# Kernel tuning notes

Measured on AMD Instinct MI355X. Metric: run time of the kernel, lower is better.

Reference implementation:

```python
"""Hybrid decoder layer with parallel head groups (Hymba-style integration).

One layer, causal at every position:
  h   = RMSNorm(x)
  P   = h @ W_in                         single combined projection, columns partitioned:
        [ pool channels (1024) | q (8x128) | k (8x128) | v (8x128) ]
  A   = multi-scale causal pooling mixer on the pool channels (4 groups, windows 2/4/8/16,
        trailing mean minus token, per-group linear map, per-channel scale)
  B   = dilated sliding-window attention, 8 heads, patterns (128,1),(512,4),(2048,16),
        keys gathered by stride, ALiBi penalty, branches merged by softmax denominators
  x   = x + concat(RMSNorm(A), RMSNorm(B)) @ W_out
  x   = x + relu(RMSNorm(x) @ W_up)^2 @ W_down
  out = RMSNorm(x)
Input x: (BATCH, SEQ, D_MODEL) float32. Output: (BATCH, SEQ, D_MODEL).
"""
import jax, jax.numpy as jnp
from jax import lax

D_MODEL = 2048
BATCH = 2
SEQ = 16384
DEPTH = 1

MIX_WIDTH = D_MODEL
POOL_WIDTH = MIX_WIDTH // 2
POOL_WINDOWS = (2, 4, 8, 16)
POOL_GROUP = POOL_WIDTH // len(POOL_WINDOWS)
ATTN_WIDTH = MIX_WIDTH - POOL_WIDTH
HEAD_DIM = 128
N_HEADS = ATTN_WIDTH // HEAD_DIM
DILATED_PATTERNS = ((128, 1), (512, 4), (2048, 16))
MAX_WINDOW = max(w for w, _ in DILATED_PATTERNS)
Q_BLOCK = 128
IN_WIDTH = POOL_WIDTH + 3 * ATTN_WIDTH
D_FF = 4 * D_MODEL
NORM_EPS = 1e-6


def rmsnorm(x, g):
    xf = x.astype(jnp.float32)
    y = xf * lax.rsqrt(jnp.mean(xf * xf, axis=-1, keepdims=True) + NORM_EPS)
    return (y * g.astype(jnp.float32)).astype(x.dtype)


def alibi_slopes():
    return 2.0 ** (-8.0 * jnp.arange(1, N_HEADS + 1, dtype=jnp.float32) / N_HEADS)


def pool_mixer(u, pool_w, pool_scale):
    B, S, _ = u.shape
    uf = u.astype(jnp.float32)
    cs = jnp.cumsum(uf, axis=1)
    pos = jnp.arange(1, S + 1, dtype=jnp.float32)[None, :, None]
    diffs = []
    for g, w in enumerate(POOL_WINDOWS):
        c = cs[..., g * POOL_GROUP:(g + 1) * POOL_GROUP]
        trailing = c - jnp.pad(c, ((0, 0), (w, 0), (0, 0)))[:, :S]
        mean = trailing / jnp.minimum(pos, float(w))
        diffs.append(mean - uf[..., g * POOL_GROUP:(g + 1) * POOL_GROUP])
    d = jnp.stack(diffs, axis=2).astype(u.dtype)
    y = jnp.einsum('bsgc,gcf->bsgf', d, pool_w).reshape(B, S, POOL_WIDTH)
    return y * pool_scale


def dilated_attention(q, k, v, slopes):
    B, S, H, Dh = q.shape
    scale = Dh ** -0.5
    kp = jnp.pad(k, ((0, 0), (MAX_WINDOW, 0), (0, 0), (0, 0)))
    vp = jnp.pad(v, ((0, 0), (MAX_WINDOW, 0), (0, 0), (0, 0)))
    qi = jnp.arange(Q_BLOCK)

    def block(b0):
        qb = lax.dynamic_slice_in_dim(q, b0, Q_BLOCK, axis=1).astype(jnp.float32) * scale
        kwin = lax.dynamic_slice_in_dim(kp, b0, Q_BLOCK + MAX_WINDOW, axis=1)
        vwin = lax.dynamic_slice_in_dim(vp, b0, Q_BLOCK + MAX_WINDOW, axis=1)
        ms, dens, nums = [], [], []
        for window, dil in DILATED_PATTERNS:
            dist = jnp.arange(window // dil + 1) * dil
            idx = qi[:, None] + MAX_WINDOW - dist[None, :]
            valid = (b0 + qi)[:, None] >= dist[None, :]
            kg = jnp.take(kwin, idx, axis=1).astype(jnp.float32)
            vg = jnp.take(vwin, idx, axis=1).astype(jnp.float32)
            s = jnp.einsum('bqhd,bqjhd->bqhj', qb, kg)
            s = s - slopes[:, None] * dist.astype(jnp.float32)[None, :]
            s = jnp.where(valid[None, :, None, :], s, -jnp.inf)
            m = jnp.max(s, axis=-1)
            p = jnp.exp(s - m[..., None])
            ms.append(m)
            dens.append(jnp.sum(p, axis=-1))
            nums.append(jnp.einsum('bqhj,bqjhd->bqhd', p, vg))
        m_all = jnp.stack(ms)
        w = jnp.exp(m_all - jnp.max(m_all, axis=0))
        den = jnp.sum(w * jnp.stack(dens), axis=0)
        num = jnp.sum(w[..., None] * jnp.stack(nums), axis=0)
        return num / den[..., None]

    starts = jnp.arange(S // Q_BLOCK) * Q_BLOCK
    out = lax.map(block, starts)
    return out.transpose(1, 0, 2, 3, 4).reshape(B, S, H * Dh).astype(q.dtype)


def setup_inputs(seed: int = 0) -> dict:
    key = jax.random.key(seed)
    ks = jax.random.split(key, 12)
    f32 = jnp.float32
    x = jax.random.normal(ks[0], (BATCH, SEQ, D_MODEL), f32)
    norm_mix_g = 1.0 + 0.05 * jax.random.normal(ks[1], (DEPTH, D_MODEL), f32)
    w_in = jax.random.normal(ks[2], (DEPTH, D_MODEL, IN_WIDTH), f32) * D_MODEL ** -0.5
    pool_w = jax.random.normal(ks[3], (DEPTH, len(POOL_WINDOWS), POOL_GROUP, POOL_GROUP), f32) * POOL_GROUP ** -0.5
    pool_scale = 1.0 + 0.1 * jax.random.normal(ks[4], (DEPTH, POOL_WIDTH), f32)
    pool_out_norm_g = 1.0 + 0.05 * jax.random.normal(ks[5], (DEPTH, POOL_WIDTH), f32)
    attn_out_norm_g = 1.0 + 0.05 * jax.random.normal(ks[6], (DEPTH, ATTN_WIDTH), f32)
    w_out = jax.random.normal(ks[7], (DEPTH, MIX_WIDTH, D_MODEL), f32) * MIX_WIDTH ** -0.5
    norm_mlp_g = 1.0 + 0.05 * jax.random.normal(ks[8], (DEPTH, D_MODEL), f32)
    w_up = jax.random.normal(ks[9], (DEPTH, D_MODEL, D_FF), f32) * D_MODEL ** -0.5
    w_down = jax.random.normal(ks[10], (DEPTH, D_FF, D_MODEL), f32) * D_FF ** -0.5
    norm_final_g = 1.0 + 0.05 * jax.random.normal(ks[11], (D_MODEL,), f32)
    return {"x": x, "norm_mix_g": norm_mix_g, "w_in": w_in, "pool_w": pool_w,
            "pool_scale": pool_scale, "pool_out_norm_g": pool_out_norm_g,
            "attn_out_norm_g": attn_out_norm_g, "w_out": w_out, "norm_mlp_g": norm_mlp_g,
            "w_up": w_up, "w_down": w_down, "norm_final_g": norm_final_g}


def reference(x, norm_mix_g, w_in, pool_w, pool_scale, pool_out_norm_g, attn_out_norm_g,
              w_out, norm_mlp_g, w_up, w_down, norm_final_g):
    B, S, _ = x.shape
    slopes = alibi_slopes()
    for l in range(DEPTH):
        h = rmsnorm(x, norm_mix_g[l])
        proj = h @ w_in[l]
        u = proj[..., :POOL_WIDTH]
        qkv = proj[..., POOL_WIDTH:].reshape(B, S, 3, N_HEADS, HEAD_DIM)
        y_pool = rmsnorm(pool_mixer(u, pool_w[l], pool_scale[l]), pool_out_norm_g[l])
        y_attn = rmsnorm(dilated_attention(qkv[:, :, 0], qkv[:, :, 1], qkv[:, :, 2], slopes),
                         attn_out_norm_g[l])
        x = x + jnp.concatenate([y_pool, y_attn], axis=-1) @ w_out[l]
        h = rmsnorm(x, norm_mlp_g[l])
        x = x + jnp.square(jax.nn.relu(h @ w_up[l])) @ w_down[l]
    return rmsnorm(x, norm_final_g)
```

## Files before the change

### kernel.hip

```cpp
#include <hip/hip_runtime.h>
#include <hip/hip_cooperative_groups.h>
#include <cstdio>
#include <cstdint>
#include <cmath>
namespace cg = cooperative_groups;
namespace pg8 {
#define PG8_LAS __attribute__((address_space(3)))
typedef unsigned short bf16_t;
typedef short bf16x8 __attribute__((ext_vector_type(8)));
typedef float f32x4 __attribute__((ext_vector_type(4)));
typedef unsigned u32x4 __attribute__((ext_vector_type(4)));
constexpr int BM = 256, BK = 64, HALF = 128, HTB = HALF * BK * 2  , STAGE_BYTES = 8 * HTB, NXCD = 8, WGM = 8;

__host__ __device__ __forceinline__ int lds_byte(int r, int c) { const int st = (r >> 4) * 2 + (c >> 5), rr = r & 15, cc = c & 31, ob = rr * 64 + cc * 2; return st * 1024 + (ob ^ (((ob >> 9) & 1) << 5)); }
__host__ __device__ __forceinline__ void stage_rc(int b, int& R, int& C) { const int st = b / 1024, sb = b % 1024, swz = sb ^ (((sb >> 9) & 1) << 5); R = (st >> 1) * 16 + swz / 64; C = (st & 1) * 32 + (swz % 64) / 2; }
__host__ __device__ __forceinline__ int perm32(int rho) { const int n = rho >> 4, i = rho & 15; return 8 * (i >> 2) + 4 * n + (i & 3); }

struct Unit { int pm, pn; };
struct Gemm { const bf16_t* A; const bf16_t* Bt; int M, N, K; };

struct StaticOrder {
    int nM, nN, nwg, G, c;
    __host__ __device__ void init(int M, int N, int G_, int c_) { nM = M / BM; nN = N / BM; nwg = nM * nN; G = G_; c = c_; }
    __host__ __device__ bool next(int i, Unit& u) const {
// ... 221 lines not shown
constexpr int BATCH = 2, SEQ = 16384, DM = 2048, M = BATCH * SEQ;
constexpr int POOLW = 1024, ATTW = 1024, NHEAD = 8, HD = 128, INW = 4096, DFF = 8192;
constexpr int PP = INW + 136;
constexpr float EPS = 1e-6f;
constexpr float QSCALE = 0.08838834764831845f * 1.4426950408889634f;
constexpr float LOG2E = 1.4426950408889634f;
constexpr int NWAVES = 8, NTHREADS = 512;

constexpr size_t MiB = 1u << 20;
constexpr size_t WS_BAR = 16384;
constexpr size_t WS_SSQ = 1 * MiB;
constexpr size_t WS_WCAT = 2 * MiB;
constexpr size_t WS_WOUT = 18 * MiB;
constexpr size_t WS_WUP = 26 * MiB;
constexpr size_t WS_WDN = 58 * MiB;
constexpr size_t WS_XN = 96 * MiB;
constexpr size_t WS_PROJ = 224 * MiB;
constexpr size_t WS_CAT = 496 * MiB;
constexpr size_t WS_OPART = 624 * MiB;
constexpr size_t WS_ML = 816 * MiB;
constexpr size_t WS_H = 224 * MiB;
constexpr size_t WS_END = 822 * MiB;
static_assert(WS_PROJ + (size_t)M * PP * 2 <= WS_CAT, "proj fits");

constexpr int RING_BYTES = 131072;
constexpr int LDS_BYTES = 147456;

#define LAS __attribute__((address_space(3)))
typedef unsigned short bf16;
typedef unsigned v4u __attribute__((ext_vector_type(4)));
typedef unsigned v2u __attribute__((ext_vector_type(2)));
typedef float f32x4 __attribute__((ext_vector_type(4)));
typedef float f32x2 __attribute__((ext_vector_type(2)));
typedef float f32x16 __attribute__((ext_vector_type(16)));
typedef short bf16x8 __attribute__((ext_vector_type(8)));
typedef short s16x4 __attribute__((ext_vector_type(4)));

__device__ __forceinline__ unsigned f2bf(float f) { unsigned u = __builtin_bit_cast(unsigned, f); return (u + 0x7fffu + ((u >> 16) & 1u)) >> 16; }
__device__ __forceinline__ unsigned pk2(float lo, float hi) { return f2bf(lo) | (f2bf(hi) << 16); }
__device__ __forceinline__ float bflo(unsigned w) { return __builtin_bit_cast(float, w << 16); }
__device__ __forceinline__ float bfhi(unsigned w) { return __builtin_bit_cast(float, w & 0xffff0000u); }
__device__ __forceinline__ float wave_sum(float v) {
#pragma unroll
    for (int o = 1; o < 64; o <<= 1) v += __shfl_xor(v, o);
    return v;
}

__device__ __forceinline__ void p0_transpose_item(const float* W, int ldw, int K, int N, bf16* WT, int row_off, int nscale, float sc, const float* kscale, LAS float* scr, int item, int lane) {
    const int nblk = N / 32, kb = item / nblk, nb = item % nblk, k0 = 64 * kb, n0 = 32 * nb;
    const float s = (n0 < nscale) ? sc : 1.0f;
    f32x4 wv[8];
#pragma unroll
    for (int i = 0; i < 8; ++i) wv[i] = *(const f32x4*)(W + (size_t)(k0 + 8 * i + (lane >> 3)) * ldw + n0 + 4 * (lane & 7));
#pragma unroll
    for (int i = 0; i < 8; ++i) { const float sk = kscale ? s * kscale[k0 + 8 * i + (lane >> 3)] : s; LAS float* d = scr + (8 * i + (lane >> 3)) * 33 + 4 * (lane & 7); d[0] = wv[i].x * sk; d[1] = wv[i].y * sk; d[2] = wv[i].z * sk; d[3] = wv[i].w * sk; }
    asm volatile("s_waitcnt lgkmcnt(0)" ::: "memory");
    const int c = lane & 7;
#pragma unroll
    for (int j = 0; j < 4; ++j) { const int n = (lane >> 3) + 8 * j; const LAS float* sp = scr + (8 * c) * 33 + n;
        v4u o; o.x = pk2(sp[0 * 33], sp[1 * 33]); o.y = pk2(sp[2 * 33], sp[3 * 33]); o.z = pk2(sp[4 * 33], sp[5 * 33]); o.w = pk2(sp[6 * 33], sp[7 * 33]);
        *(v4u*)(WT + (size_t)(row_off + n0 + n) * K + k0 + 8 * c) = o; }
    asm volatile("s_waitcnt lgkmcnt(0)" ::: "memory");
}
template <bool BF> __device__ __forceinline__ void rms_row(const float* xrow, const float* g, void* orow, int lane) {
    const f32x4* xr = (const f32x4*)xrow + lane; const f32x4* gr = (const f32x4*)g + lane;
    f32x4 v[8]; float s = 0.f;
#pragma unroll
    for (int j = 0; j < 8; ++j) { v[j] = xr[64 * j]; s += (v[j].x * v[j].x + v[j].y * v[j].y) + (v[j].z * v[j].z + v[j].w * v[j].w); }
    const float rstd = 1.0f / sqrtf(wave_sum(s) * (1.0f / DM) + EPS);
#pragma unroll
    for (int j = 0; j < 8; ++j) { const f32x4 gg = gr[64 * j]; const f32x4 o = v[j] * rstd * gg;
        if (BF) { v2u w; w.x = pk2(o.x, o.y); w.y = pk2(o.z, o.w); ((v2u*)orow)[64 * j + lane] = w; }
        else ((f32x4*)orow)[64 * j + lane] = o; }
}

constexpr int TILE_B = 8192;
constexpr int WAVE_LDS = 2 * TILE_B;
__device__ __forceinline__ int crow(int r, int hi) { return (r & 3) + 8 * (r >> 2) + 4 * hi; }
__device__ __forceinline__ int swz16(int row) { return ((row & 3) << 2) | ((row >> 2) & 3); }
__device__ __forceinline__ s16x4 vtr(const LAS char* p) { typedef short v4i16_t __attribute__((ext_vector_type(4))); return __builtin_bit_cast(s16x4, __builtin_amdgcn_ds_read_tr16_b64_v4i16((LAS v4i16_t*)p)); }
__device__ __forceinline__ unsigned cvtpk(float lo, float hi) { unsigned r; asm("v_cvt_pk_bf16_f32 %0, %1, %2" : "=v"(r) : "v"(lo), "v"(hi)); return r; }

constexpr int ATT_P = 3, ATT_R = 4, ATT_STEPS = 36, SLOT_B = 2 * TILE_B, OST_OFF = ATT_R * SLOT_B;
__device__ __forceinline__ void attn_wg_unit(const bf16* __restrict__ proj, bf16* __restrict__ opart, f32x2* __restrict__ ml, int wgu, LAS char* lds, int wave, int lane, const int pv) {
    const int p = wgu >> 8, rem = wgu & 255, bh = rem >> 4, b = bh >> 3, h = bh & 7, blk0 = (rem & 15) * 32;
    const int ls = 2 * p, r = blk0 >> (9 - ls), ib0 = blk0 & ((512 >> ls) - 1);
    const int q = lane & 31, hi = lane >> 5;
    const size_t rowbase = (size_t)b * SEQ + r;
    const float sl = __builtin_amdgcn_exp2f(-(float)(h + 1)) * LOG2E * (float)(1 << ls);
    const float b4 = sl * (float)(4 * hi);
    LAS char* ost = lds + OST_OFF + wave * TILE_B;
    const int lr = lane >> 4, c0 = (lane & 15) ^ (lr << 2);
    const int swzq = swz16(q);
    const int kb = q * 256 + 16 * (hi ^ swzq);
    const int qq = (lane & 15) >> 2, pp = lane & 3, bk = (lane >> 4) & 1;
    const int vb = TILE_B + (4 * hi + qq) * 256 + 8 * (pp & 1) + 16 * ((2 * bk + (pp >> 1)) ^ hi ^ (qq << 2));
    const int ob = q * 256 + 8 * hi + 16 * swzq;
    const size_t rstep = ((size_t)PP * 2) << ls;
    const char* KVu = (const char*)(proj + rowbase * PP + POOLW + ATTW + h * HD) + (size_t)(4 * wave) * rstep;
    const unsigned voff = (unsigned)((((size_t)lr << ls) * PP + (c0 ^ (wave & 3)) * 8) * 2);
    const int kbmax = (512 >> ls) - 1;
#define ATT_DMA(t_) do { int kbi_ = ib0 - 4 + (t_); kbi_ = kbi_ < 0 ? 0 : (kbi_ > kbmax ? kbmax : kbi_); if (pv == 3) kbi_ = 0; const char* ub_ = KVu + (size_t)(kbi_ * 32) * rstep + voff; \
        LAS char* sl_ = lds + ((t_) & (ATT_R - 1)) * SLOT_B + wave * 1024; \
        __builtin_amdgcn_global_load_lds((const unsigned*)ub_, (LAS unsigned*)sl_, 16, 0, 0); \
        __builtin_amdgcn_global_load_lds((const unsigned*)(ub_ + ATTW * 2), (LAS unsigned*)(sl_ + TILE_B), 16, 0, 0); } while (0)
    const char* Qu = (const char*)(proj + rowbase * PP + POOLW + h * HD);
    unsigned voffq[4];
#pragma unroll
    for (int x = 0; x < 4; ++x) voffq[x] = (unsigned)((((size_t)lr << ls) * PP + (c0 ^ x) * 8) * 2);
#define ATT_QDMA(j_) do { const char* uq_ = Qu + (size_t)((ib0 + (j_)) * 32) * rstep; _Pragma("unroll") for (int jj_ = 0; jj_ < 8; ++jj_) \
        __builtin_amdgcn_global_load_lds((const unsigned*)(uq_ + (size_t)(4 * jj_) * rstep + voffq[jj_ & 3]), (LAS unsigned*)(ost + jj_ * 1024), 16, 0, 0); } while (0)
    asm volatile("s_waitcnt lgkmcnt(0)" ::: "memory");
    __builtin_amdgcn_s_barrier();
    asm volatile("" ::: "memory");
    int jcur = wave;
    ATT_QDMA(jcur);
    ATT_DMA(0); ATT_DMA(1); ATT_DMA(2);
    float m = -1e30f, l = 0.f;
    f32x16 o[4];
#pragma unroll
    for (int c = 0; c < 4; ++c)
#pragma unroll
        for (int e = 0; e < 16; ++e) o[c][e] = 0.f;
#define ATT_FINALIZE() do { \
        float lt_; { auto rr_ = __builtin_amdgcn_permlane32_swap(__float_as_uint(l), __float_as_uint(l), false, false); lt_ = __uint_as_float(rr_[0]) + __uint_as_float(rr_[1]); } \
        const float inv_ = 1.0f / lt_; const size_t qrow_ = rowbase + ((size_t)((ib0 + jcur) * 32 + q) << ls); \
        _Pragma("unroll") for (int c = 0; c < 4; ++c) _Pragma("unroll") for (int g4 = 0; g4 < 4; ++g4) { v2u w_; w_.x = cvtpk(o[c][4 * g4] * inv_, o[c][4 * g4 + 1] * inv_); w_.y = cvtpk(o[c][4 * g4 + 2] * inv_, o[c][4 * g4 + 3] * inv_); \
            *(LAS v2u*)(ost + (ob ^ (16 * (4 * c + g4)))) = w_; } \
        asm volatile("s_waitcnt lgkmcnt(0)" ::: "memory"); \
        bf16* Ob_ = opart + ((size_t)p * M + rowbase) * ATTW + h * HD; \
        if (pv == 0) { _Pragma("unroll") for (int j = 0; j < 8; ++j) { const v4u w_ = *(const LAS v4u*)(ost + j * 1024 + lane * 16); \
            *(v4u*)(Ob_ + ((size_t)((ib0 + jcur) * 32 + 4 * j + lr) << ls) * ATTW + (c0 ^ (j & 3)) * 8) = w_; } \
            if (hi == 0) ml[((size_t)p * M + qrow_) * NHEAD + h] = (f32x2){m, lt_}; } \
        asm volatile("s_waitcnt lgkmcnt(0)" ::: "memory"); \
        m = -1e30f; l = 0.f; \
        _Pragma("unroll") for (int c = 0; c < 4; ++c) _Pragma("unroll") for (int e = 0; e < 16; ++e) o[c][e] = 0.f; } while (0)
    for (int t = 0; t < ATT_STEPS; ++t) {
        asm volatile("s_waitcnt vmcnt(4)" ::: "memory");
        __builtin_amdgcn_s_barrier();
        asm volatile("" ::: "memory");
        ATT_DMA(t + ATT_P);
        const int kt = t - jcur;
        if (kt == 5) {
            ATT_FINALIZE();
            jcur += 8;
            if (jcur < 32) ATT_QDMA(jcur);
        } else if (kt >= 0 && kt <= 4 && ib0 - 4 + t >= 0 && pv != 4) {
            const LAS char* slot = lds + (t & (ATT_R - 1)) * SLOT_B;
            f32x16 s;
#pragma unroll
            for (int e = 0; e < 16; ++e) s[e] = 0.f;
#pragma unroll
            for (int ss = 0; ss < 8; ++ss) {
                const bf16x8 kf = *(const LAS bf16x8*)(slot + (kb ^ (32 * ss))), qv = *(const LAS bf16x8*)(ost + (kb ^ (32 * ss)));
                s = __builtin_amdgcn_mfma_f32_32x32x16_bf16(kf, qv, s, 0, 0, 0); }
            s16x4 vr[4][4];
#pragma unroll
            for (int c = 0; c < 2; ++c)
#pragma unroll
                for (int kk = 0; kk < 4; ++kk) vr[c][kk] = vtr(slot + ((vb ^ (16 * ((4 * c) ^ (2 * (kk & 1))))) + 2048 * kk));
            const int dbase = q + 128 - 32 * kt;
            float mx = -INFINITY;
            if (kt == 0 || kt == 4) {
#pragma unroll
                for (int e = 0; e < 16; ++e) { const int dl = dbase - crow(e, hi); float v = __builtin_fmaf(sl, (float)((e & 3) + 8 * (e >> 2)), s[e]); v = (dl < 0 || dl > 128) ? -INFINITY : v; s[e] = v; mx = fmaxf(mx, v); }
            } else {
#pragma unroll
                for (int e = 0; e < 16; ++e) { const float v = __builtin_fmaf(sl, (float)((e & 3) + 8 * (e >> 2)), s[e]); s[e] = v; mx = fmaxf(mx, v); }
            }
            mx += b4;
            { auto rr = __builtin_amdgcn_permlane32_swap(__float_as_uint(mx), __float_as_uint(mx), false, false); mx = fmaxf(__uint_as_float(rr[0]), __uint_as_float(rr[1])); }
            const float sd = sl * (float)dbase;
            const float mc = mx - sd;
            if (__any(mc > m + 8.0f)) {
                const float mn = fmaxf(m, mc), alpha = __builtin_amdgcn_exp2f(m - mn);
                m = mn; l *= alpha;
#pragma unroll
                for (int c = 0; c < 4; ++c)
#pragma unroll
                    for (int e = 0; e < 16; ++e) o[c][e] *= alpha;
            }
            const float sh = m + sd - b4;
            float ps = 0.f;
#pragma unroll
            for (int e = 0; e < 16; ++e) { s[e] = __builtin_amdgcn_exp2f(s[e] - sh); ps += s[e]; }
            l += ps;
            v4u pw0, pw1;
            pw0.x = cvtpk(s[0], s[1]); pw0.y = cvtpk(s[2], s[3]); pw0.z = cvtpk(s[4], s[5]); pw0.w = cvtpk(s[6], s[7]);
            pw1.x = cvtpk(s[8], s[9]); pw1.y = cvtpk(s[10], s[11]); pw1.z = cvtpk(s[12], s[13]); pw1.w = cvtpk(s[14], s[15]);
            const bf16x8 pf0 = __builtin_bit_cast(bf16x8, pw0), pf1 = __builtin_bit_cast(bf16x8, pw1);
#pragma unroll
            for (int c = 2; c < 4; ++c)
#pragma unroll
                for (int kk = 0; kk < 4; ++kk) vr[c][kk] = vtr(slot + ((vb ^ (16 * ((4 * c) ^ (2 * (kk & 1))))) + 2048 * kk));
#pragma unroll
            for (int c = 0; c < 4; ++c) {
                const bf16x8 vf0 = (bf16x8){vr[c][0][0], vr[c][0][1], vr[c][0][2], vr[c][0][3], vr[c][1][0], vr[c][1][1], vr[c][1][2], vr[c][1][3]};
                const bf16x8 vf1 = (bf16x8){vr[c][2][0], vr[c][2][1], vr[c][2][2], vr[c][2][3], vr[c][3][0], vr[c][3][1], vr[c][3][2], vr[c][3][3]};
                o[c] = __builtin_amdgcn_mfma_f32_32x32x16_bf16(vf0, pf0, o[c], 0, 0, 0);
                o[c] = __builtin_amdgcn_mfma_f32_32x32x16_bf16(vf1, pf1, o[c], 0, 0, 0); }
            asm volatile("s_waitcnt lgkmcnt(0)" ::: "memory");
        }
    }
    if (jcur < 32) ATT_FINALIZE();
#undef ATT_FINALIZE
#undef ATT_DMA
#undef ATT_QDMA
}

__device__ __forceinline__ void merge_row(const bf16* __restrict__ proj, const bf16* __restrict__ opart, const f32x2* __restrict__ ml, const float* __restrict__ gp, const float* __restrict__ ga,
                                          bf16* __restrict__ cat, int row, int lane) {
    const int t = row & (SEQ - 1), c0 = lane * 16;
    float y[16];
    {
        const int w = 2 << (lane >> 4), cnt = (t + 1 < w) ? t + 1 : w;
        float acc[16];
#pragma unroll
        for (int j = 0; j < 16; ++j) acc[j] = 0.f;
#pragma unroll
        for (int hb = 0; hb < 2; ++hb) {
            v4u za[8], zb[8];
#pragma unroll
            for (int i = 0; i < 8; ++i) { const int ii = 8 * hb + i; const v4u* zp = (const v4u*)(proj + (size_t)(row - (ii < cnt ? ii : 0)) * PP + c0); za[i] = zp[0]; zb[i] = zp[1]; }
#pragma unroll
            for (int i = 0; i < 8; ++i) {
                const int ii = 8 * hb + i; const v4u a = za[i], b = zb[i]; const float mk = (ii == 0) ? -(float)(cnt - 1) : ((ii < cnt) ? 1.0f : 0.0f);
                float f[16] = {bflo(a.x), bfhi(a.x), bflo(a.y), bfhi(a.y), bflo(a.z), bfhi(a.z), bflo(a.w), bfhi(a.w), bflo(b.x), bfhi(b.x), bflo(b.y), bfhi(b.y), bflo(b.z), bfhi(b.z), bflo(b.w), bfhi(b.w)};
#pragma unroll
                for (int j = 0; j < 16; ++j) acc[j] += mk * f[j];
            }
        }
        const float ic = 1.0f / (float)cnt;
#pragma unroll
        for (int j = 0; j < 16; ++j) y[j] = acc[j] * ic;
    }
    {
        float ss = 0.f;
#pragma unroll
        for (int j = 0; j < 16; ++j) ss += y[j] * y[j];
        const float rstd = 1.0f / sqrtf(wave_sum(ss) * (1.0f / POOLW) + EPS);
        const f32x4* g4 = (const f32x4*)(gp + c0);
        v4u o0, o1; const f32x4 ga0 = g4[0], ga1 = g4[1], ga2 = g4[2], ga3 = g4[3];
        o0.x = pk2(y[0] * rstd * ga0.x, y[1] * rstd * ga0.y); o0.y = pk2(y[2] * rstd * ga0.z, y[3] * rstd * ga0.w);
        o0.z = pk2(y[4] * rstd * ga1.x, y[5] * rstd * ga1.y); o0.w = pk2(y[6] * rstd * ga1.z, y[7] * rstd * ga1.w);
        o1.x = pk2(y[8] * rstd * ga2.x, y[9] * rstd * ga2.y); o1.y = pk2(y[10] * rstd * ga2.z, y[11] * rstd * ga2.w);
        o1.z = pk2(y[12] * rstd * ga3.x, y[13] * rstd * ga3.y); o1.w = pk2(y[14] * rstd * ga3.z, y[15] * rstd * ga3.w);
        v4u* cp = (v4u*)(cat + (size_t)row * DM + c0); cp[0] = o0; cp[1] = o1;
    }
    {
        const int hd = lane >> 3;
        const f32x2 s0 = ml[((size_t)0 * M + row) * NHEAD + hd], s1 = ml[((size_t)1 * M + row) * NHEAD + hd], s2 = ml[((size_t)2 * M + row) * NHEAD + hd];
        const float mx = fmaxf(s0.x, fmaxf(s1.x, s2.x));
        float w0 = __builtin_amdgcn_exp2f(s0.x - mx) * s0.y, w1 = __builtin_amdgcn_exp2f(s1.x - mx) * s1.y, w2 = __builtin_amdgcn_exp2f(s2.x - mx) * s2.y;
        const float iw = 1.0f / (w0 + w1 + w2); w0 *= iw; w1 *= iw; w2 *= iw;
#pragma unroll
        for (int j = 0; j < 16; ++j) y[j] = 0.f;
#pragma unroll
        for (int i = 0; i < 3; ++i) {
            const float wi = i == 0 ? w0 : (i == 1 ? w1 : w2);
            const v4u* op = (const v4u*)(opart + ((size_t)i * M + row) * ATTW + c0);
            const v4u a = op[0], b = op[1];
            float f[16] = {bflo(a.x), bfhi(a.x), bflo(a.y), bfhi(a.y), bflo(a.z), bfhi(a.z), bflo(a.w), bfhi(a.w), bflo(b.x), bfhi(b.x), bflo(b.y), bfhi(b.y), bflo(b.z), bfhi(b.z), bflo(b.w), bfhi(b.w)};
#pragma unroll
            for (int j = 0; j < 16; ++j) y[j] += wi * f[j];
        }
        float ss = 0.f;
#pragma unroll
        for (int j = 0; j < 16; ++j) ss += y[j] * y[j];
        const float rstd = 1.0f / sqrtf(wave_sum(ss) * (1.0f / ATTW) + EPS);
        const f32x4* g4 = (const f32x4*)(ga + c0);
        v4u o0, o1; const f32x4 ga0 = g4[0], ga1 = g4[1], ga2 = g4[2], ga3 = g4[3];
        o0.x = pk2(y[0] * rstd * ga0.x, y[1] * rstd * ga0.y); o0.y = pk2(y[2] * rstd * ga0.z, y[3] * rstd * ga0.w);
        o0.z = pk2(y[4] * rstd * ga1.x, y[5] * rstd * ga1.y); o0.w = pk2(y[6] * rstd * ga1.z, y[7] * rstd * ga1.w);
        o1.x = pk2(y[8] * rstd * ga2.x, y[9] * rstd * ga2.y); o1.y = pk2(y[10] * rstd * ga2.z, y[11] * rstd * ga2.w);
        o1.z = pk2(y[12] * rstd * ga3.x, y[13] * rstd * ga3.y); o1.w = pk2(y[14] * rstd * ga3.z, y[15] * rstd * ga3.w);
        v4u* cp = (v4u*)(cat + (size_t)row * DM + POOLW + c0); cp[0] = o0; cp[1] = o1;
    }
}

#define XB_TMO      128
#define XB_XCNT(j)  (256  + 64 * (j))
#define XB_XSUB(j)  (1280 + 64 * (j))
#define XB_XGEN(j)  (2304 + 64 * (j))
#define XB_TOP      3328
#define XB_TOPGEN   3392
#define XCD_BAR_WORDS 3456
#define XB_SPIN_CAP (1u << 18)

// ... 75 lines not shown
#define REP(k) for (int rep_ = 0; rep_ < ((PROBE_REP) == (k) ? 2 : 1); ++rep_)
struct Args { const float* in[12]; float* out; unsigned char* ws; int ph_lo, ph_hi; };

__global__ void __launch_bounds__(NTHREADS, 2) fwd_mega(Args args) {
    extern __shared__ __attribute__((aligned(16))) unsigned char lds_raw[];
    LAS unsigned char* lds = (LAS unsigned char*)lds_raw;
    const int tid = threadIdx.x, lane = tid & 63, wave = __builtin_amdgcn_readfirstlane(tid >> 6);
    const int G = gridDim.x, bx = blockIdx.x;
    const int gw = bx * NWAVES + wave, NGW = G * NWAVES;
    unsigned char* ws = args.ws;
    const float* x = args.in[0]; const float* g_mix = args.in[1]; const float* w_in = args.in[2]; const float* pool_w = args.in[3]; const float* pool_scale = args.in[4];
    const float* g_pool = args.in[5]; const float* g_attn = args.in[6]; const float* w_out = args.in[7]; const float* g_mlp = args.in[8]; const float* w_up = args.in[9];
    const float* w_down = args.in[10]; const float* g_fin = args.in[11];
    float* out = args.out;
    bf16* WCAT = (bf16*)(ws + WS_WCAT); bf16* WOUT = (bf16*)(ws + WS_WOUT); bf16* WUP = (bf16*)(ws + WS_WUP); bf16* WDN = (bf16*)(ws + WS_WDN);
    bf16* XN = (bf16*)(ws + WS_XN); bf16* PROJ = (bf16*)(ws + WS_PROJ); bf16* CAT = (bf16*)(ws + WS_CAT); bf16* OPART = (bf16*)(ws + WS_OPART);
    f32x2* ML = (f32x2*)(ws + WS_ML); bf16* HB = (bf16*)(ws + WS_H); float* SSQ = (float*)(ws + WS_SSQ);
    const int lo = args.ph_lo, hi = args.ph_hi;
#define IN(k) (lo <= (k) && (k) < hi)
#define SEAM(k) do { if (IN(k) && IN((k) + 1)) { if ((k) == 0) { cg::this_grid().sync(); xbar = xcd_barrier_post((unsigned*)(ws + WS_BAR), (volatile LAS unsigned*)(lds + RING_BYTES + 320)); } else xcd_barrier(xbar); } } while (0)
    XcdBarrier xbar; xbar.bar = (unsigned*)(ws + WS_BAR); xbar.x = 0; xbar.st = (volatile LAS unsigned*)(lds + RING_BYTES + 320);
    if (lo == 0 && hi == N_PHASES) {
        if (bx == 0) for (int i = tid; i < XCD_BAR_WORDS; i += NTHREADS) __hip_atomic_store((unsigned*)(ws + WS_BAR) + i, 0u, __ATOMIC_RELAXED, __HIP_MEMORY_SCOPE_AGENT);
        if (tid < 2) ((volatile LAS unsigned*)(lds + RING_BYTES + 320))[tid] = 0u;
        __syncthreads();
    }

    if (IN(0)) REP(0) {
        const int pv0 = rep_ == 0 ? 0 : PROBE_VAR;
        for (int i = bx * NTHREADS + tid; i < 2 * M; i += G * NTHREADS) SSQ[i] = 0.f;
        if (pv0 == 0 || pv0 == 1)
        {
            LAS float* wt = (LAS float*)lds;
            const int f = tid & 255, kh = tid >> 8;
            for (int tile = bx; tile < 512; tile += G) {
                const int g = tile >> 7, k0 = (tile & 127) * 16;
#pragma unroll
                for (int j = 0; j < 8; ++j) { const int idx = tid + 512 * j, kk = idx >> 8, c = idx & 255; wt[kk * 256 + c] = w_in[(size_t)(k0 + kk) * INW + g * 256 + c]; }
                __syncthreads();
                float acc[8];
#pragma unroll
                for (int kk = 0; kk < 8; ++kk) acc[kk] = 0.f;
                const float* pw = pool_w + (size_t)g * 65536 + f;
                for (int cb = 0; cb < 256; cb += 32) {
                    float pv_[32];
#pragma unroll
                    for (int i = 0; i < 32; ++i) pv_[i] = pw[(cb + i) * 256];
#pragma unroll
                    for (int i = 0; i < 32; i += 4)
#pragma unroll
                        for (int kk = 0; kk < 8; ++kk) { const f32x4 v = *(const LAS f32x4*)(wt + (8 * kh + kk) * 256 + cb + i); acc[kk] += (pv_[i] * v.x + pv_[i + 1] * v.y) + (pv_[i + 2] * v.z + pv_[i + 3] * v.w); }
                }
                const float sc = pool_scale[g * 256 + f];
                v4u o; o.x = pk2(acc[0] * sc, acc[1] * sc); o.y = pk2(acc[2] * sc, acc[3] * sc); o.z = pk2(acc[4] * sc, acc[5] * sc); o.w = pk2(acc[6] * sc, acc[7] * sc);
                *(v4u*)(WCAT + (size_t)(g * 256 + f) * DM + k0 + 8 * kh) = o;
                __syncthreads();
            }
        }
        if (pv0 == 0 || pv0 == 2)
        {
            LAS float* scr = (LAS float*)(lds + wave * 16384);
            constexpr int I_QKV = (DM / 64) * (3 * ATTW / 32), I_O = (DM / 64) * (DM / 32), I_U = (DM / 64) * (DFF / 32), I_D = (DFF / 64) * (DM / 32);
            for (int it = gw; it < I_QKV + I_O + I_U + I_D; it += NGW) {
                int r = it;
                if (r < I_QKV) { p0_transpose_item(w_in + POOLW, INW, DM, 3 * ATTW, WCAT, POOLW, ATTW, QSCALE, nullptr, scr, r, lane); continue; } r -= I_QKV;
                if (r < I_O) { p0_transpose_item(w_out, DM, DM, DM, WOUT, 0, 0, 1.f, nullptr, scr, r, lane); continue; } r -= I_O;
                if (r < I_U) { p0_transpose_item(w_up, DFF, DM, DFF, WUP, 0, 0, 1.f, g_mlp, scr, r, lane); continue; } r -= I_U;
                p0_transpose_item(w_down, DM, DFF, DM, WDN, 0, 0, 1.f, nullptr, scr, r, lane);
            }
        }
        if (pv0 == 0 || pv0 == 3)
        for (int m = gw; m < M; m += NGW) rms_row<true>(x + (size_t)m * DM, g_mix, XN + (size_t)m * DM, lane);
    }
    SEAM(0);
    for (int xs_ = 0; xs_ < PROBE_SYNC; ++xs_) cg::this_grid().sync();
    if (IN(1)) REP(1) {
        __syncthreads();
        pg8::Gemm g{XN, WCAT, M, INW, DM}; pg8::RepOrder<(PROBE_GEMM == 1 ? 2 : 1)> S; S.init(M, INW, G, bx);
        pg8::EpiBf16Act<0> E{PROJ, PP, nullptr, 0.f, 0.f};
        pg8::gemm_phase<pg8::EpiBf16Act<0>, pg8::RepOrder<(PROBE_GEMM == 1 ? 2 : 1)>, PG8_ALIGN, PG8_SP2>(lds, g, S, E);
    }
    SEAM(1);
    if (IN(2)) REP(2) {
        for (int u = bx; u < 768; u += G) attn_wg_unit(PROJ, OPART, ML, u, (LAS char*)lds, wave, lane, rep_ == 0 ? 0 : PROBE_VAR);
        asm volatile("s_waitcnt vmcnt(0)" ::: "memory");
        __syncthreads();
    }
    SEAM(2);
    if (IN(3)) REP(3) {
        for (int m = gw; m < M; m += NGW) merge_row(PROJ, OPART, ML, g_pool, g_attn, CAT, m, lane);
    }
    SEAM(3);
    if (IN(4)) REP(4) {
        __syncthreads();
        pg8::Gemm g{CAT, WOUT, M, DM, DM}; pg8::RepOrder<(PROBE_GEMM == 4 ? 2 : 1)> S; S.init(M, DM, G, bx);
        pg8::EpiResBf16<false> E{x, XN, DM, SSQ};
        pg8::gemm_phase<pg8::EpiResBf16<false>, pg8::RepOrder<(PROBE_GEMM == 4 ? 2 : 1)>, PG8_ALIGN, PG8_SP2>(lds, g, S, E);
    }
    SEAM(4);
    if (IN(6)) REP(6) {
        __syncthreads();
        pg8::Gemm g{XN, WUP, M, DFF, DM}; pg8::RepOrder<(PROBE_GEMM == 6 ? 2 : 1)> S; S.init(M, DFF, G, bx);
        pg8::EpiBf16Act<2> E{HB, DFF, SSQ, 1.0f / DM, EPS};
        pg8::gemm_phase<pg8::EpiBf16Act<2>, pg8::RepOrder<(PROBE_GEMM == 6 ? 2 : 1)>, PG8_ALIGN, PG8_SP2>(lds, g, S, E);
    }
    SEAM(6);
    if (IN(7)) REP(7) {
        __syncthreads();
        pg8::Gemm g{HB, WDN, M, DM, DFF}; pg8::StaticOrder S; S.init(M, DM, G, bx);
        pg8::EpiResBf16<true> E{XN, XN, DM, SSQ + M};
        pg8::gemm_phase<pg8::EpiResBf16<true>, pg8::StaticOrder, PG8_ALIGN, PG8_SP2>(lds, g, S, E);
    }
    SEAM(7);
    if (IN(8)) REP(8) {
        for (int m = gw; m < M; m += NGW) {
            const float rstd = 1.0f / sqrtf(SSQ[M + m] * (1.0f / DM) + EPS);
            const v4u* xr = (const v4u*)(XN + (size_t)m * DM) + lane; const f32x4* gr = (const f32x4*)g_fin + 2 * lane; f32x4* orow = (f32x4*)(out + (size_t)m * DM) + 2 * lane;
            v4u w[4];
#pragma unroll
            for (int j = 0; j < 4; ++j) w[j] = xr[64 * j];
#pragma unroll
            for (int j = 0; j < 4; ++j) { const f32x4 g0 = gr[128 * j], g1 = gr[128 * j + 1];
                orow[128 * j] = (f32x4){bflo(w[j].x) * rstd * g0.x, bfhi(w[j].x) * rstd * g0.y, bflo(w[j].y) * rstd * g0.z, bfhi(w[j].y) * rstd * g0.w};
                orow[128 * j + 1] = (f32x4){bflo(w[j].z) * rstd * g1.x, bfhi(w[j].z) * rstd * g1.y, bflo(w[j].w) * rstd * g1.z, bfhi(w[j].w) * rstd * g1.w}; }
        }
    }
#undef IN
#undef SEAM
}

extern "C" void kernel_launch(void* const* d_in, const int* in_sizes, int n_in, void* d_out, int out_size, void* d_ws, size_t ws_size, hipStream_t stream) {
    static int grid = 0;
    if (grid == 0) {
        if (n_in != 12 || in_sizes[0] != M * DM || out_size != M * DM || ws_size < WS_END) { fprintf(stderr, "kernel_launch: unexpected shapes (n_in %d, in0 %d, out %d, ws %zu); nothing launched\n", n_in, n_in > 0 ? in_sizes[0] : -1, out_size, ws_size); grid = -1; return; }
        int dev = 0, cus = 0, per_cu = 0;
        if (hipGetDevice(&dev) != hipSuccess || hipDeviceGetAttribute(&cus, hipDeviceAttributeMultiprocessorCount, dev) != hipSuccess) { fprintf(stderr, "kernel_launch: device query failed\n"); grid = -1; return; }
        if (hipFuncSetAttribute((const void*)fwd_mega, hipFuncAttributeMaxDynamicSharedMemorySize, LDS_BYTES) != hipSuccess) { fprintf(stderr, "kernel_launch: hipFuncSetAttribute failed\n"); grid = -1; return; }
        if (hipOccupancyMaxActiveBlocksPerMultiprocessor(&per_cu, (const void*)fwd_mega, NTHREADS, LDS_BYTES) != hipSuccess || per_cu < 1) { fprintf(stderr, "kernel_launch: occupancy query gave %d\n", per_cu); per_cu = 1; }
        (void)hipGetLastError();
        grid = cus * per_cu;
    }
    if (grid < 0) return;
    Args a{};
    for (int i = 0; i < 12; ++i) a.in[i] = (const float*)d_in[i];
    a.out = (float*)d_out; a.ws = (unsigned char*)d_ws;
#if MK_N_LAUNCHES == 1
    a.ph_lo = 0; a.ph_hi = N_PHASES;
    void* kargs[] = {&a};
    hipError_t e = hipLaunchCooperativeKernel((const void*)fwd_mega, dim3(grid), dim3(NTHREADS), kargs, LDS_BYTES, stream);
    if (e != hipSuccess) fprintf(stderr, "kernel_launch: cooperative launch failed: %s (grid %d)\n", hipGetErrorString(e), grid);
#else
    for (int ph = 0; ph < N_PHASES; ++ph) {
        a.ph_lo = ph; a.ph_hi = ph + 1;
        hipLaunchKernelGGL(fwd_mega, dim3(grid), dim3(NTHREADS), LDS_BYTES, stream, a);
    }
#endif
}
```

Before: 3.013 ms.

## Unroll attention step loop into per-tile templated stages with tuned vmcnt waits

Restructures the dilated attention inner loop. The runtime-branching step loop becomes an explicitly scheduled sequence of five templated tile calls per query block, so masking is resolved at compile time and the finalize/Q-prefetch slots are laid out statically. The global-load waits are relaxed (vmcnt 21/13/6 instead of a uniform 4), so more DMA stays in flight around the Q reload. The debug probe-variant parameter is also removed. The risk is that a wrong vmcnt count could read LDS before data arrives, and the larger unrolled body raises code size and register pressure.

Result: faster. 2.945 ms (-2.3%).

```diff
diff --git a/kernel.hip b/kernel.hip
--- a/kernel.hip
+++ b/kernel.hip
@@ -327,25 +327,80 @@
 __device__ __forceinline__ unsigned cvtpk(float lo, float hi) { unsigned r; asm("v_cvt_pk_bf16_f32 %0, %1, %2" : "=v"(r) : "v"(lo), "v"(hi)); return r; }
 
 constexpr int ATT_P = 3, ATT_R = 4, ATT_STEPS = 36, SLOT_B = 2 * TILE_B, OST_OFF = ATT_R * SLOT_B;
-__device__ __forceinline__ void attn_wg_unit(const bf16* __restrict__ proj, bf16* __restrict__ opart, f32x2* __restrict__ ml, int wgu, LAS char* lds, int wave, int lane, const int pv) {
+struct AttLane { int q, hi, kb, vb; float sl, b4; };
+template <int KT> __device__ __forceinline__ void attn_tile(const LAS char* slot, const LAS char* ost, const AttLane& L, f32x16 (&o)[4], float& m, float& l) {
+    f32x16 s;
+#pragma unroll
+    for (int e = 0; e < 16; ++e) s[e] = 0.f;
+#pragma unroll
+    for (int ss = 0; ss < 8; ++ss) {
+        const bf16x8 kf = *(const LAS bf16x8*)(slot + (L.kb ^ (32 * ss))), qv = *(const LAS bf16x8*)(ost + (L.kb ^ (32 * ss)));
+        s = __builtin_amdgcn_mfma_f32_32x32x16_bf16(kf, qv, s, 0, 0, 0); }
+    s16x4 vr[4][4];
+#pragma unroll
+    for (int c = 0; c < 2; ++c)
+#pragma unroll
+        for (int kk = 0; kk < 4; ++kk) vr[c][kk] = vtr(slot + ((L.vb ^ (16 * ((4 * c) ^ (2 * (kk & 1))))) + 2048 * kk));
+    const int dbase = L.q + 128 - 32 * KT;
+    float mx = -INFINITY;
+#pragma unroll
+    for (int e = 0; e < 16; ++e) { float v = __builtin_fmaf(L.sl, (float)((e & 3) + 8 * (e >> 2)), s[e]);
+        if (KT == 0 || KT == 4) { const int dl = dbase - crow(e, L.hi); v = (dl < 0 || dl > 128) ? -INFINITY : v; }
+        s[e] = v; mx = fmaxf(mx, v); }
+    mx += L.b4;
+    { auto rr = __builtin_amdgcn_permlane32_swap(__float_as_uint(mx), __float_as_uint(mx), false, false); mx = fmaxf(__uint_as_float(rr[0]), __uint_as_float(rr[1])); }
+    const float sd = L.sl * (float)dbase;
+    const float mc = mx - sd;
+    if (__any(mc > m + 8.0f)) {
+        const float mn = fmaxf(m, mc), alpha = __builtin_amdgcn_exp2f(m - mn);
+        m = mn; l *= alpha;
+#pragma unroll
+        for (int c = 0; c < 4; ++c)
+#pragma unroll
+            for (int e = 0; e < 16; ++e) o[c][e] *= alpha;
+    }
+    const float sh = m + sd - L.b4;
+    float ps = 0.f;
+#pragma unroll
+    for (int e = 0; e < 16; ++e) { s[e] = __builtin_amdgcn_exp2f(s[e] - sh); ps += s[e]; }
+    l += ps;
+    v4u pw0, pw1;
+    pw0.x = cvtpk(s[0], s[1]); pw0.y = cvtpk(s[2], s[3]); pw0.z = cvtpk(s[4], s[5]); pw0.w = cvtpk(s[6], s[7]);
+    pw1.x = cvtpk(s[8], s[9]); pw1.y = cvtpk(s[10], s[11]); pw1.z = cvtpk(s[12], s[13]); pw1.w = cvtpk(s[14], s[15]);
+    const bf16x8 pf0 = __builtin_bit_cast(bf16x8, pw0), pf1 = __builtin_bit_cast(bf16x8, pw1);
+#pragma unroll
+    for (int c = 2; c < 4; ++c)
+#pragma unroll
+        for (int kk = 0; kk < 4; ++kk) vr[c][kk] = vtr(slot + ((L.vb ^ (16 * ((4 * c) ^ (2 * (kk & 1))))) + 2048 * kk));
+#pragma unroll
+    for (int c = 0; c < 4; ++c) {
+        const bf16x8 vf0 = (bf16x8){vr[c][0][0], vr[c][0][1], vr[c][0][2], vr[c][0][3], vr[c][1][0], vr[c][1][1], vr[c][1][2], vr[c][1][3]};
+        const bf16x8 vf1 = (bf16x8){vr[c][2][0], vr[c][2][1], vr[c][2][2], vr[c][2][3], vr[c][3][0], vr[c][3][1], vr[c][3][2], vr[c][3][3]};
+        o[c] = __builtin_amdgcn_mfma_f32_32x32x16_bf16(vf0, pf0, o[c], 0, 0, 0);
+        o[c] = __builtin_amdgcn_mfma_f32_32x32x16_bf16(vf1, pf1, o[c], 0, 0, 0); }
+    asm volatile("s_waitcnt lgkmcnt(0)" ::: "memory");
+}
+
+__device__ __forceinline__ void attn_wg_unit(const bf16* __restrict__ proj, bf16* __restrict__ opart, f32x2* __restrict__ ml, int wgu, LAS char* lds, int wave, int lane) {
     const int p = wgu >> 8, rem = wgu & 255, bh = rem >> 4, b = bh >> 3, h = bh & 7, blk0 = (rem & 15) * 32;
     const int ls = 2 * p, r = blk0 >> (9 - ls), ib0 = blk0 & ((512 >> ls) - 1);
     const int q = lane & 31, hi = lane >> 5;
     const size_t rowbase = (size_t)b * SEQ + r;
-    const float sl = __builtin_amdgcn_exp2f(-(float)(h + 1)) * LOG2E * (float)(1 << ls);
-    const float b4 = sl * (float)(4 * hi);
+    AttLane L; L.q = q; L.hi = hi;
+    L.sl = __builtin_amdgcn_exp2f(-(float)(h + 1)) * LOG2E * (float)(1 << ls);
+    L.b4 = L.sl * (float)(4 * hi);
     LAS char* ost = lds + OST_OFF + wave * TILE_B;
     const int lr = lane >> 4, c0 = (lane & 15) ^ (lr << 2);
     const int swzq = swz16(q);
-    const int kb = q * 256 + 16 * (hi ^ swzq);
+    L.kb = q * 256 + 16 * (hi ^ swzq);
     const int qq = (lane & 15) >> 2, pp = lane & 3, bk = (lane >> 4) & 1;
-    const int vb = TILE_B + (4 * hi + qq) * 256 + 8 * (pp & 1) + 16 * ((2 * bk + (pp >> 1)) ^ hi ^ (qq << 2));
+    L.vb = TILE_B + (4 * hi + qq) * 256 + 8 * (pp & 1) + 16 * ((2 * bk + (pp >> 1)) ^ hi ^ (qq << 2));
     const int ob = q * 256 + 8 * hi + 16 * swzq;
     const size_t rstep = ((size_t)PP * 2) << ls;
     const char* KVu = (const char*)(proj + rowbase * PP + POOLW + ATTW + h * HD) + (size_t)(4 * wave) * rstep;
     const unsigned voff = (unsigned)((((size_t)lr << ls) * PP + (c0 ^ (wave & 3)) * 8) * 2);
     const int kbmax = (512 >> ls) - 1;
-#define ATT_DMA(t_) do { int kbi_ = ib0 - 4 + (t_); kbi_ = kbi_ < 0 ? 0 : (kbi_ > kbmax ? kbmax : kbi_); if (pv == 3) kbi_ = 0; const char* ub_ = KVu + (size_t)(kbi_ * 32) * rstep + voff; \
+#define ATT_DMA(t_) do { int kbi_ = ib0 - 4 + (t_); kbi_ = kbi_ < 0 ? 0 : (kbi_ > kbmax ? kbmax : kbi_); const char* ub_ = KVu + (size_t)(kbi_ * 32) * rstep + voff; \
         LAS char* sl_ = lds + ((t_) & (ATT_R - 1)) * SLOT_B + wave * 1024; \
         __builtin_amdgcn_global_load_lds((const unsigned*)ub_, (LAS unsigned*)sl_, 16, 0, 0); \
         __builtin_amdgcn_global_load_lds((const unsigned*)(ub_ + ATTW * 2), (LAS unsigned*)(sl_ + TILE_B), 16, 0, 0); } while (0)
@@ -355,100 +410,58 @@
     for (int x = 0; x < 4; ++x) voffq[x] = (unsigned)((((size_t)lr << ls) * PP + (c0 ^ x) * 8) * 2);
 #define ATT_QDMA(j_) do { const char* uq_ = Qu + (size_t)((ib0 + (j_)) * 32) * rstep; _Pragma("unroll") for (int jj_ = 0; jj_ < 8; ++jj_) \
         __builtin_amdgcn_global_load_lds((const unsigned*)(uq_ + (size_t)(4 * jj_) * rstep + voffq[jj_ & 3]), (LAS unsigned*)(ost + jj_ * 1024), 16, 0, 0); } while (0)
+#define ATT_TOP(VM_) do { asm volatile("s_waitcnt vmcnt(" #VM_ ")" ::: "memory"); __builtin_amdgcn_s_barrier(); asm volatile("" ::: "memory"); ATT_DMA(t + ATT_P); } while (0)
     asm volatile("s_waitcnt lgkmcnt(0)" ::: "memory");
     __builtin_amdgcn_s_barrier();
     asm volatile("" ::: "memory");
-    int jcur = wave;
-    ATT_QDMA(jcur);
+    ATT_QDMA(wave);
     ATT_DMA(0); ATT_DMA(1); ATT_DMA(2);
-    float m = -1e30f, l = 0.f;
-    f32x16 o[4];
-#pragma unroll
-    for (int c = 0; c < 4; ++c)
-#pragma unroll
-        for (int e = 0; e < 16; ++e) o[c][e] = 0.f;
-#define ATT_FINALIZE() do { \
-        float lt_; { auto rr_ = __builtin_amdgcn_permlane32_swap(__float_as_uint(l), __float_as_uint(l), false, false); lt_ = __uint_as_float(rr_[0]) + __uint_as_float(rr_[1]); } \
-        const float inv_ = 1.0f / lt_; const size_t qrow_ = rowbase + ((size_t)((ib0 + jcur) * 32 + q) << ls); \
-        _Pragma("unroll") for (int c = 0; c < 4; ++c) _Pragma("unroll") for (int g4 = 0; g4 < 4; ++g4) { v2u w_; w_.x = cvtpk(o[c][4 * g4] * inv_, o[c][4 * g4 + 1] * inv_); w_.y = cvtpk(o[c][4 * g4 + 2] * inv_, o[c][4 * g4 + 3] * inv_); \
-            *(LAS v2u*)(ost + (ob ^ (16 * (4 * c + g4)))) = w_; } \
-        asm volatile("s_waitcnt lgkmcnt(0)" ::: "memory"); \
-        bf16* Ob_ = opart + ((size_t)p * M + rowbase) * ATTW + h * HD; \
-        if (pv == 0) { _Pragma("unroll") for (int j = 0; j < 8; ++j) { const v4u w_ = *(const LAS v4u*)(ost + j * 1024 + lane * 16); \
-            *(v4u*)(Ob_ + ((size_t)((ib0 + jcur) * 32 + 4 * j + lr) << ls) * ATTW + (c0 ^ (j & 3)) * 8) = w_; } \
-            if (hi == 0) ml[((size_t)p * M + qrow_) * NHEAD + h] = (f32x2){m, lt_}; } \
-        asm volatile("s_waitcnt lgkmcnt(0)" ::: "memory"); \
-        m = -1e30f; l = 0.f; \
-        _Pragma("unroll") for (int c = 0; c < 4; ++c) _Pragma("unroll") for (int e = 0; e < 16; ++e) o[c][e] = 0.f; } while (0)
-    for (int t = 0; t < ATT_STEPS; ++t) {
-        asm volatile("s_waitcnt vmcnt(4)" ::: "memory");
-        __builtin_amdgcn_s_barrier();
-        asm volatile("" ::: "memory");
-        ATT_DMA(t + ATT_P);
-        const int kt = t - jcur;
-        if (kt == 5) {
-            ATT_FINALIZE();
-            jcur += 8;
-            if (jcur < 32) ATT_QDMA(jcur);
-        } else if (kt >= 0 && kt <= 4 && ib0 - 4 + t >= 0 && pv != 4) {
-            const LAS char* slot = lds + (t & (ATT_R - 1)) * SLOT_B;
-            f32x16 s;
-#pragma unroll
-            for (int e = 0; e < 16; ++e) s[e] = 0.f;
-#pragma unroll
-            for (int ss = 0; ss < 8; ++ss) {
-                const bf16x8 kf = *(const LAS bf16x8*)(slot + (kb ^ (32 * ss))), qv = *(const LAS bf16x8*)(ost + (kb ^ (32 * ss)));
-                s = __builtin_amdgcn_mfma_f32_32x32x16_bf16(kf, qv, s, 0, 0, 0); }
-            s16x4 vr[4][4];
-#pragma unroll
-            for (int c = 0; c < 2; ++c)
-#pragma unroll
-                for (int kk = 0; kk < 4; ++kk) vr[c][kk] = vtr(slot + ((vb ^ (16 * ((4 * c) ^ (2 * (kk & 1))))) + 2048 * kk));
-            const int dbase = q + 128 - 32 * kt;
-            float mx = -INFINITY;
-            if (kt == 0 || kt == 4) {
-#pragma unroll
-                for (int e = 0; e < 16; ++e) { const int dl = dbase - crow(e, hi); float v = __builtin_fmaf(sl, (float)((e & 3) + 8 * (e >> 2)), s[e]); v = (dl < 0 || dl > 128) ? -INFINITY : v; s[e] = v; mx = fmaxf(mx, v); }
-            } else {
-#pragma unroll
-                for (int e = 0; e < 16; ++e) { const float v = __builtin_fmaf(sl, (float)((e & 3) + 8 * (e >> 2)), s[e]); s[e] = v; mx = fmaxf(mx, v); }
-            }
-            mx += b4;
-            { auto rr = __builtin_amdgcn_permlane32_swap(__float_as_uint(mx), __float_as_uint(mx), false, false); mx = fmaxf(__uint_as_float(rr[0]), __uint_as_float(rr[1])); }
-            const float sd = sl * (float)dbase;
-            const float mc = mx - sd;
-            if (__any(mc > m + 8.0f)) {
-                const float mn = fmaxf(m, mc), alpha = __builtin_amdgcn_exp2f(m - mn);
-                m = mn; l *= alpha;
-#pragma unroll
-                for (int c = 0; c < 4; ++c)
-#pragma unroll
-                    for (int e = 0; e < 16; ++e) o[c][e] *= alpha;
-            }
-            const float sh = m + sd - b4;
-            float ps = 0.f;
-#pragma unroll
-            for (int e = 0; e < 16; ++e) { s[e] = __builtin_amdgcn_exp2f(s[e] - sh); ps += s[e]; }
-            l += ps;
-            v4u pw0, pw1;
-            pw0.x = cvtpk(s[0], s[1]); pw0.y = cvtpk(s[2], s[3]); pw0.z = cvtpk(s[4], s[5]); pw0.w = cvtpk(s[6], s[7]);
-            pw1.x = cvtpk(s[8], s[9]); pw1.y = cvtpk(s[10], s[11]); pw1.z = cvtpk(s[12], s[13]); pw1.w = cvtpk(s[14], s[15]);
-            const bf16x8 pf0 = __builtin_bit_cast(bf16x8, pw0), pf1 = __builtin_bit_cast(bf16x8, pw1);
-#pragma unroll
-            for (int c = 2; c < 4; ++c)
-#pragma unroll
-                for (int kk = 0; kk < 4; ++kk) vr[c][kk] = vtr(slot + ((vb ^ (16 * ((4 * c) ^ (2 * (kk & 1))))) + 2048 * kk));
-#pragma unroll
-            for (int c = 0; c < 4; ++c) {
-                const bf16x8 vf0 = (bf16x8){vr[c][0][0], vr[c][0][1], vr[c][0][2], vr[c][0][3], vr[c][1][0], vr[c][1][1], vr[c][1][2], vr[c][1][3]};
-                const bf16x8 vf1 = (bf16x8){vr[c][2][0], vr[c][2][1], vr[c][2][2], vr[c][2][3], vr[c][3][0], vr[c][3][1], vr[c][3][2], vr[c][3][3]};
-                o[c] = __builtin_amdgcn_mfma_f32_32x32x16_bf16(vf0, pf0, o[c], 0, 0, 0);
-                o[c] = __builtin_amdgcn_mfma_f32_32x32x16_bf16(vf1, pf1, o[c], 0, 0, 0); }
+    int t = 0;
+    for (int i = 0; i < wave; ++i) { ATT_TOP(4); ++t; }
+    for (int blk = 0; blk < 4; ++blk) {
+        const int jcur = wave + 8 * blk;
+        float m = -1e30f, l = 0.f;
+        f32x16 o[4];
+#pragma unroll
+        for (int c = 0; c < 4; ++c)
+#pragma unroll
+            for (int e = 0; e < 16; ++e) o[c][e] = 0.f;
+        if (blk == 0) ATT_TOP(4); else ATT_TOP(21);
+        asm volatile("s_waitcnt vmcnt(6)" ::: "memory");
+        if (ib0 - 4 + t >= 0) attn_tile<0>(lds + (t & (ATT_R - 1)) * SLOT_B, ost, L, o, m, l);
+        ++t;
+        ATT_TOP(4); if (ib0 - 4 + t >= 0) attn_tile<1>(lds + (t & (ATT_R - 1)) * SLOT_B, ost, L, o, m, l); ++t;
+        ATT_TOP(4); if (ib0 - 4 + t >= 0) attn_tile<2>(lds + (t & (ATT_R - 1)) * SLOT_B, ost, L, o, m, l); ++t;
+        ATT_TOP(4); if (ib0 - 4 + t >= 0) attn_tile<3>(lds + (t & (ATT_R - 1)) * SLOT_B, ost, L, o, m, l); ++t;
+        ATT_TOP(4); attn_tile<4>(lds + (t & (ATT_R - 1)) * SLOT_B, ost, L, o, m, l); ++t;
+        if (t < ATT_STEPS) ATT_TOP(4);
+        {
+            float lt; { auto rr = __builtin_amdgcn_permlane32_swap(__float_as_uint(l), __float_as_uint(l), false, false); lt = __uint_as_float(rr[0]) + __uint_as_float(rr[1]); }
+            const float inv = 1.0f / lt; const size_t qrow = rowbase + ((size_t)((ib0 + jcur) * 32 + q) << ls);
+#pragma unroll
+            for (int c = 0; c < 4; ++c)
+#pragma unroll
+                for (int g4 = 0; g4 < 4; ++g4) { v2u w; w.x = cvtpk(o[c][4 * g4] * inv, o[c][4 * g4 + 1] * inv); w.y = cvtpk(o[c][4 * g4 + 2] * inv, o[c][4 * g4 + 3] * inv);
+                    *(LAS v2u*)(ost + (ob ^ (16 * (4 * c + g4)))) = w; }
             asm volatile("s_waitcnt lgkmcnt(0)" ::: "memory");
-        }
-    }
-    if (jcur < 32) ATT_FINALIZE();
-#undef ATT_FINALIZE
+            bf16* Ob = opart + ((size_t)p * M + rowbase) * ATTW + h * HD;
+#pragma unroll
+            for (int j = 0; j < 8; ++j) { const v4u w = *(const LAS v4u*)(ost + j * 1024 + lane * 16);
+                *(v4u*)(Ob + ((size_t)((ib0 + jcur) * 32 + 4 * j + lr) << ls) * ATTW + (c0 ^ (j & 3)) * 8) = w; }
+            if (hi == 0) ml[((size_t)p * M + qrow) * NHEAD + h] = (f32x2){m, lt};
+            asm volatile("s_waitcnt lgkmcnt(0)" ::: "memory");
+        }
+        if (t < ATT_STEPS) ++t;
+        if (blk < 3) {
+            ATT_QDMA(jcur + 8);
+            ATT_TOP(21); ++t; ATT_TOP(21); ++t;
+        } else {
+            if (t < ATT_STEPS) { ATT_TOP(13); ++t; }
+            if (t < ATT_STEPS) { ATT_TOP(13); ++t; }
+        }
+    }
+    while (t < ATT_STEPS) { ATT_TOP(4); ++t; }
+#undef ATT_TOP
 #undef ATT_DMA
 #undef ATT_QDMA
 }
@@ -690,7 +703,7 @@
     }
     SEAM(1);
     if (IN(2)) REP(2) {
-        for (int u = bx; u < 768; u += G) attn_wg_unit(PROJ, OPART, ML, u, (LAS char*)lds, wave, lane, rep_ == 0 ? 0 : PROBE_VAR);
+        for (int u = bx; u < 768; u += G) attn_wg_unit(PROJ, OPART, ML, u, (LAS char*)lds, wave, lane);
         asm volatile("s_waitcnt vmcnt(0)" ::: "memory");
         __syncthreads();
     }
```
